# Optimization experiments

Measured on AMD Instinct MI355X. Metric: run time of the kernel, lower is better.

The kernel has to match this reference:

```python
import math
import jax, jax.numpy as jnp
from jax import lax

D_MODEL = 4096
BATCH = 1
SEQ = 8192
DEPTH = 1
DEC_BATCH = 128
DEC_SEQ = 4
PAST_LEN = 8192

MIX_WIDTH = D_MODEL
GLA_WIDTH = MIX_WIDTH // 2
SWA_WIDTH = MIX_WIDTH - GLA_WIDTH
GLA_HEADS = 4
GLA_DV = GLA_WIDTH // GLA_HEADS
GLA_DK = GLA_DV // 2
GLA_QK = GLA_HEADS * GLA_DK
GLA_LR = 16
GLA_TAU = 16.0
GLA_CHUNK = 64
HEAD_DIM = 128
SWA_HEADS = SWA_WIDTH // HEAD_DIM
SWA_KV_HEADS = 4
SWA_GROUP = SWA_HEADS // SWA_KV_HEADS
SWA_Q = SWA_HEADS * HEAD_DIM
SWA_KV = SWA_KV_HEADS * HEAD_DIM
WINDOW = 128
D_FF = 256 * ((8 * D_MODEL // 3 + 255) // 256)
CONV_W = 3
NORM_EPS = 1e-6
NEG_INF = -1e30
IN_SIZES = (GLA_QK, GLA_QK, GLA_WIDTH, GLA_WIDTH, GLA_LR, SWA_Q, SWA_KV, SWA_KV)
IN_WIDTH = sum(IN_SIZES)


def rmsnorm(x, g):
    xf = x.astype(jnp.float32)
    y = xf * lax.rsqrt(jnp.mean(xf * xf, axis=-1, keepdims=True) + NORM_EPS)
    return (y * g.astype(jnp.float32)).astype(x.dtype)


def alibi_slopes():
    return jnp.exp2(-8.0 * jnp.arange(1, SWA_HEADS + 1, dtype=jnp.float32) / SWA_HEADS)


def gla_chunked(q, k, v, log_a, s0):
    B, L, H, dk = q.shape
    dv = v.shape[-1]
    C = math.gcd(L, GLA_CHUNK)
    NC = L // C
    f32 = jnp.float32
    q = q.astype(f32).reshape(B, NC, C, H, dk)
    k = k.astype(f32).reshape(B, NC, C, H, dk)
    v = v.astype(f32).reshape(B, NC, C, H, dv)
    b = jnp.cumsum(log_a.astype(f32).reshape(B, NC, C, H, dk), axis=2)
    qg = q * jnp.exp(b)
    kg = k * jnp.exp(-b)
    causal = jnp.tril(jnp.ones((C, C), dtype=bool))
    A = jnp.einsum('bnthk,bnshk->bnhts', qg, kg)
    A = jnp.where(causal, A, 0.0)
    o_intra = jnp.einsum('bnhts,bnshv->bnthv', A, v)
    b_last = b[:, :, -1]
    kd = k * jnp.exp(b_last[:, :, None] - b)
    dS = jnp.einsum('bnshk,bnshv->bnhkv', kd, v)
    decay = jnp.exp(b_last)

    def step(S, xs):
        qg_n, dS_n, dec_n = xs
        o_n = jnp.einsum('bthk,bhkv->bthv', qg_n, S)
        S = dec_n[..., None] * S + dS_n
        return S, o_n

    xs = (jnp.moveaxis(qg, 1, 0), jnp.moveaxis(dS, 1, 0), jnp.moveaxis(decay, 1, 0))
    s_final, o_inter = lax.scan(step, s0.astype(f32), xs)
    o = o_intra + jnp.moveaxis(o_inter, 0, 1)
    return o.reshape(B, L, H, dv), s_final.astype(s0.dtype)


def sink_attention(q, k, v, dist, valid, sinks):
    slopes = alibi_slopes().reshape(SWA_KV_HEADS, SWA_GROUP)
    s = jnp.einsum('bnqhgd,bnkhd->bnhgqk', q, k,
                   preferred_element_type=jnp.float32) * (HEAD_DIM ** -0.5)
    s = s - slopes[None, None, :, :, None, None] * dist[None, :, None, None]
    s = jnp.where(valid[None, :, None, None], s, NEG_INF)
    sink = jnp.broadcast_to(
        sinks.astype(jnp.float32).reshape(SWA_KV_HEADS, SWA_GROUP)[None, None, :, :, None, None],
        s.shape[:-1] + (1,))
    p = jax.nn.softmax(jnp.concatenate([s, sink], axis=-1), axis=-1)[..., :-1]
    return jnp.einsum('bnhgqk,bnkhd->bnqhgd', p.astype(v.dtype), v)


def swa_prompt(q, k, v, sinks):
    B, L = q.shape[:2]
    W = WINDOW
    NB = L // W
    qb = q.reshape(B, NB, W, SWA_KV_HEADS, SWA_GROUP, HEAD_DIM)
    pad = jnp.zeros((B, W, SWA_KV_HEADS, HEAD_DIM), k.dtype)
    def band(t):
        prev = jnp.concatenate([pad, t], axis=1)[:, :L].reshape(B, NB, W, SWA_KV_HEADS, HEAD_DIM)
        cur = t.reshape(B, NB, W, SWA_KV_HEADS, HEAD_DIM)
        return jnp.concatenate([prev, cur], axis=2)
    kb, vb = band(k), band(v)
    blk = jnp.arange(NB)[:, None, None]
    q_pos = blk * W + jnp.arange(W)[None, :, None]
    k_pos = (blk - 1) * W + jnp.arange(2 * W)[None, None, :]
    d = q_pos - k_pos
    valid = (d >= 0) & (d <= WINDOW) & (k_pos >= 0)
    o = sink_attention(qb, kb, vb, d.astype(jnp.float32), valid, sinks)
    return o.reshape(B, L, SWA_KV_HEADS, SWA_GROUP, HEAD_DIM)


def swa_sample(q, k, v, k_buf, v_buf, sinks):
    L = q.shape[1]
    wb = k_buf.shape[1]
    kc = jnp.concatenate([k_buf.astype(k.dtype), k], axis=1)
    vc = jnp.concatenate([v_buf.astype(v.dtype), v], axis=1)
    k_pos = PAST_LEN - wb + jnp.arange(wb + L)
    q_pos = PAST_LEN + jnp.arange(L)
    d = (q_pos[:, None] - k_pos[None, :])[None]
    valid = (d >= 0) & (d <= WINDOW) & (k_pos[None, None, :] >= 0)
    o = sink_attention(q[:, None], kc[:, None], vc[:, None], d.astype(jnp.float32), valid, sinks)
    return o[:, 0], kc[:, -wb:], vc[:, -wb:]


def trunk_layer(x, c, lp, s0, kv_buf, conv_buf):
    (w_ada, b_ada, g_norm, w_in, w_a_up, b_a, g_gla, swa_sinks,
     w_o, w_up, w_conv, b_conv, w_down) = lp
    B, L, _ = x.shape
    mod = jax.nn.silu(c) @ w_ada + b_ada
    sh1, sc1, gt1, sh2, sc2, gt2 = jnp.split(mod, 6, axis=-1)

    h = rmsnorm(x, g_norm[0]) * (1.0 + sc1[:, None]) + sh1[:, None]
    proj = h @ w_in
    offs = []
    acc = 0
    for sz in IN_SIZES[:-1]:
        acc += sz
        offs.append(acc)
    gq, gk, gv, gr, ga, sq, sk, sv = jnp.split(proj, offs, axis=-1)

    log_a = jax.nn.log_sigmoid((ga @ w_a_up + b_a).astype(jnp.float32)) / GLA_TAU
    o_gla, s_new = gla_chunked(
        gq.reshape(B, L, GLA_HEADS, GLA_DK) * (GLA_DK ** -0.5),
        gk.reshape(B, L, GLA_HEADS, GLA_DK),
        gv.reshape(B, L, GLA_HEADS, GLA_DV),
        log_a.reshape(B, L, GLA_HEADS, GLA_DK), s0)
    o_gla = rmsnorm(o_gla, g_gla) * jax.nn.silu(gr.reshape(B, L, GLA_HEADS, GLA_DV))

    q = sq.reshape(B, L, SWA_KV_HEADS, SWA_GROUP, HEAD_DIM)
    k = sk.reshape(B, L, SWA_KV_HEADS, HEAD_DIM)
    v = sv.reshape(B, L, SWA_KV_HEADS, HEAD_DIM)
    if kv_buf is None:
        o_swa = swa_prompt(q, k, v, swa_sinks)
        wp = min(WINDOW, L)
        kb_new, vb_new = k[:, L - wp:], v[:, L - wp:]
    else:
        o_swa, kb_new, vb_new = swa_sample(q, k, v, kv_buf[0], kv_buf[1], swa_sinks)

    mix = jnp.concatenate([o_gla.reshape(B, L, GLA_WIDTH).astype(x.dtype),
                           o_swa.reshape(B, L, SWA_WIDTH).astype(x.dtype)], axis=-1)
    x = x + gt1[:, None] * (mix @ w_o)

    h2 = rmsnorm(x, g_norm[1]) * (1.0 + sc2[:, None]) + sh2[:, None]
    u = h2 @ w_up
    ue = jnp.concatenate([conv_buf.astype(u.dtype), u], axis=1)
    uc = b_conv
    for j in range(CONV_W):
        uc = uc + w_conv[j] * ue[:, j:j + L]
    gate, val = jnp.split(uc, 2, axis=-1)
    x = x + gt2[:, None] * ((jax.nn.silu(gate) * val) @ w_down)
    conv_new = ue[:, -(CONV_W - 1):]
    return x, s_new, kb_new, vb_new, conv_new


def setup_inputs(seed: int = 0) -> dict:
    key = jax.random.key(seed)
    ks = jax.random.split(key, 32)
    nrm = lambda k, shape, s: jax.random.normal(k, shape, jnp.float32) * s
    wb = min(WINDOW, PAST_LEN)
    F2 = 2 * D_FF
    return {
        "x_prompt": nrm(ks[0], (BATCH, SEQ, D_MODEL), 1.0),
        "x_sample": nrm(ks[1], (DEC_BATCH, DEC_SEQ, D_MODEL), 1.0),
        "c_prompt": nrm(ks[2], (BATCH, D_MODEL), 1.0),
        "c_sample": nrm(ks[3], (DEC_BATCH, D_MODEL), 1.0),
        "state_gla": nrm(ks[4], (DEPTH, DEC_BATCH, GLA_HEADS, GLA_DK, GLA_DV), 0.5),
        "state_swa_k": nrm(ks[5], (DEPTH, DEC_BATCH, wb, SWA_KV_HEADS, HEAD_DIM), 1.0),
        "state_swa_v": nrm(ks[6], (DEPTH, DEC_BATCH, wb, SWA_KV_HEADS, HEAD_DIM), 1.0),
        "state_ffn_conv": nrm(ks[7], (DEPTH, DEC_BATCH, CONV_W - 1, F2), 1.0),
        "w_ada": nrm(ks[8], (DEPTH, D_MODEL, 6 * D_MODEL), D_MODEL ** -0.5),
        "b_ada": nrm(ks[9], (DEPTH, 6 * D_MODEL), 0.02),
        "g_norm": 1.0 + nrm(ks[10], (DEPTH, 2, D_MODEL), 0.02),
        "w_in": nrm(ks[11], (DEPTH, D_MODEL, IN_WIDTH), D_MODEL ** -0.5),
        "w_a_up": nrm(ks[12], (DEPTH, GLA_LR, GLA_QK), GLA_LR ** -0.5),
        "b_a": nrm(ks[13], (DEPTH, GLA_QK), 0.1),
        "g_gla": 1.0 + nrm(ks[14], (DEPTH, GLA_DV), 0.02),
        "swa_sinks": nrm(ks[15], (DEPTH, SWA_HEADS), 0.5),
        "w_o": nrm(ks[16], (DEPTH, MIX_WIDTH, D_MODEL), MIX_WIDTH ** -0.5),
        "w_up": nrm(ks[17], (DEPTH, D_MODEL, F2), D_MODEL ** -0.5),
        "w_conv": nrm(ks[18], (DEPTH, CONV_W, F2), CONV_W ** -0.5),
        "b_conv": nrm(ks[19], (DEPTH, F2), 0.02),
        "w_down": nrm(ks[20], (DEPTH, D_FF, D_MODEL), D_FF ** -0.5),
        "g_final": 1.0 + nrm(ks[21], (D_MODEL,), 0.02),
    }


def reference(x_prompt, x_sample, c_prompt, c_sample, state_gla, state_swa_k, state_swa_v,
              state_ffn_conv, w_ada, b_ada, g_norm, w_in, w_a_up, b_a, g_gla, swa_sinks,
              w_o, w_up, w_conv, b_conv, w_down, g_final):
    yp, ys = x_prompt, x_sample
    Bp = x_prompt.shape[0]
    gla_p, kp, vp, cp = [], [], [], []
    gla_s, kss, vss, cs = [], [], [], []
    for l in range(DEPTH):
        lp = (w_ada[l], b_ada[l], g_norm[l], w_in[l], w_a_up[l], b_a[l], g_gla[l],
              swa_sinks[l], w_o[l], w_up[l], w_conv[l], b_conv[l], w_down[l])
        s0_p = jnp.zeros((Bp, GLA_HEADS, GLA_DK, GLA_DV), state_gla.dtype)
        conv0_p = jnp.zeros((Bp, CONV_W - 1, 2 * D_FF), state_ffn_conv.dtype)
        yp, s_p, k_p, v_p, c_p = trunk_layer(yp, c_prompt, lp, s0_p, None, conv0_p)
        ys, s_s, k_s, v_s, c_s = trunk_layer(ys, c_sample, lp, state_gla[l],
                                             (state_swa_k[l], state_swa_v[l]), state_ffn_conv[l])
        gla_p.append(s_p); kp.append(k_p); vp.append(v_p); cp.append(c_p)
        gla_s.append(s_s); kss.append(k_s); vss.append(v_s); cs.append(c_s)
    y_prompt = rmsnorm(yp, g_final)
    y_sample = rmsnorm(ys, g_final)
    return (y_prompt, y_sample,
            jnp.stack(gla_p), jnp.stack(kp), jnp.stack(vp), jnp.stack(cp),
            jnp.stack(gla_s), jnp.stack(kss), jnp.stack(vss), jnp.stack(cs))
```

## Files before the change

### kernel.hip

```cpp
#include <hip/hip_runtime.h>
#include <cstdio>
#include <cstdint>
namespace pg8 {
#define PG8_LAS __attribute__((address_space(3)))
typedef unsigned short bf16_t;
typedef short bf16x8 __attribute__((ext_vector_type(8)));
typedef float f32x4 __attribute__((ext_vector_type(4)));
typedef unsigned u32x4 __attribute__((ext_vector_type(4)));
constexpr int BM = 256, BK = 64, HALF = 128, HTB = HALF * BK * 2  , STAGE_BYTES = 8 * HTB, NXCD = 8, WGM = 8;

__host__ __device__ __forceinline__ int lds_byte(int r, int c) { const int st = (r >> 4) * 2 + (c >> 5), rr = r & 15, cc = c & 31, ob = rr * 64 + cc * 2; return st * 1024 + (ob ^ (((ob >> 9) & 1) << 5)); }
__host__ __device__ __forceinline__ void stage_rc(int b, int& R, int& C) { const int st = b / 1024, sb = b % 1024, swz = sb ^ (((sb >> 9) & 1) << 5); R = (st >> 1) * 16 + swz / 64; C = (st & 1) * 32 + (swz % 64) / 2; }
__host__ __device__ __forceinline__ int perm32(int rho) { const int n = rho >> 4, i = rho & 15; return 8 * (i >> 2) + 4 * n + (i & 3); }

struct Unit { int pm, pn, kt0, nt; };
struct Gemm { const bf16_t* A; const bf16_t* Bt; int M, N, K; };

struct StaticOrder {
    int nM, nN, nwg, G, c, ntk;
    __host__ __device__ void init(int M, int N, int G_, int c_, int K) { nM = M / BM; nN = N / BM; nwg = nM * nN; G = G_; c = c_; ntk = K / BK; }
    __host__ __device__ bool next(int i, Unit& u) const {
        const long L = (long)i * G + c; if (L >= nwg) return false;
        int wgid = (int)L; { const int q = nwg / NXCD, r = nwg % NXCD, xcd = wgid % NXCD, off = wgid / NXCD; wgid = (xcd < r ? xcd * (q + 1) : r * (q + 1) + (xcd - r) * q) + off; }
        const int nig = WGM * nN, gid = wgid / nig, fm = gid * WGM, gsz = (nM - fm) < WGM ? (nM - fm) : WGM;
// ... 96 lines not shown
#pragma unroll
                for (int m = 0; m < 4; ++m) { float* orow = sl + (size_t)(row0 + ai * HALF + m * 16 - 8192) * 4096 + col0;
#pragma unroll
                    for (int bj = 0; bj < 2; ++bj) { *(f32x4*)(orow + bj * HALF) = acc[ai][bj][m][0]; *(f32x4*)(orow + bj * HALF + 4) = acc[ai][bj][m][1]; } }
        }
    }
};

template <class Epi, class Sched, bool ALIGN_EPI = false, bool SP2 = false>
__device__ __forceinline__ void gemm_phase(PG8_LAS unsigned char* lds, const Gemm g, const Sched& S, const Epi& E) {
    const int tid = threadIdx.x, wid = __builtin_amdgcn_readfirstlane(tid >> 6), lane = tid & 63, wr = wid >> 2, wc = wid & 3, fr = lane & 15, fq = lane >> 4;
    const int K = g.K;
    unsigned voffA[2], voffB[2];
#pragma unroll
    for (int i = 0; i < 2; ++i) { int R, C; stage_rc(tid * 16 + i * 8192, R, C); const int Rb = Epi::PERM ? ((R & ~31) + perm32(R & 31)) : R;
        (void)R; (void)C; (void)Rb; voffA[i] = (unsigned)(tid * 16 + i * 8192); voffB[i] = voffA[i]; }
    const size_t kstep = (size_t)HTB;
    const size_t kstepB = (size_t)HTB;
    static_assert(Epi::PERM, "the pre-tiled weight copies carry the PERM row order");
    const size_t hstep = (size_t)HALF * K * 2;
    const size_t tstep = 2 * hstep;
    const unsigned ldsw = (unsigned)wid * 1024u;
    const int aoff = lds_byte(wr * 64 + fr, fq * 8), boff = lds_byte(wc * 32 + fr, fq * 8);
#define PG8_SA(b, h) (((b) * 2 + (h)) * HTB)
#define PG8_SB(b, h) ((4 + (b) * 2 + (h)) * HTB)
#define PG8_STAGE(bufoff, gbase, voff) do { _Pragma("unroll") for (int _i = 0; _i < 2; ++_i) \
        __builtin_amdgcn_global_load_lds((const unsigned*)((const char*)(gbase) + (voff)[_i]), (PG8_LAS unsigned*)(lds + (bufoff) + ldsw + _i * 8192), 16, 0, 0); } while (0)
#define PG8_LDA(dst, b, h) do { _Pragma("unroll") for (int m = 0; m < 4; ++m) _Pragma("unroll") for (int k = 0; k < 2; ++k) dst[m][k] = *(const PG8_LAS bf16x8*)(lds + PG8_SA(b, h) + aoff + m * 2048 + k * 1024); } while (0)
#define PG8_LDB(dst, b, h) do { _Pragma("unroll") for (int n = 0; n < 2; ++n) _Pragma("unroll") for (int k = 0; k < 2; ++k) dst[n][k] = *(const PG8_LAS bf16x8*)(lds + PG8_SB(b, h) + boff + n * 2048 + k * 1024); } while (0)
#define PG8_MMA(ai, bj, At, Bt) do { __builtin_amdgcn_s_setprio(1); _Pragma("unroll") for (int m = 0; m < 4; ++m) _Pragma("unroll") for (int n = 0; n < 2; ++n) _Pragma("unroll") for (int k = 0; k < 2; ++k) \
        acc[ai][bj][m][n] = __builtin_amdgcn_mfma_f32_16x16x32_bf16(Bt[n][k], At[m][k], acc[ai][bj][m][n], 0, 0, 0); __builtin_amdgcn_s_setprio(0); } while (0)
#define PG8_WAIT_V(n) asm volatile("s_waitcnt vmcnt(" #n ")" ::: "memory")
// ... 130 lines not shown
constexpr size_t O_Y = 0, O_GLA_P = 35651584, O_K_P = 36175872, O_V_P = 36241408, O_CONV_P = 36306944, O_GLA_S = 36350976, O_K_S = 103459840, O_V_S = 111848448, O_CONV_S = 120237056, O_END = 125873152;
constexpr int LDS_BYTES = 147456, LDS_SCR = 1024;

#define GAS __attribute__((address_space(1)))
#define LAS __attribute__((address_space(3)))
#define DI __device__ __forceinline__
typedef unsigned short bf16;
typedef unsigned u32x4 __attribute__((ext_vector_type(4)));
typedef unsigned u32x2 __attribute__((ext_vector_type(2)));
typedef float f32x4 __attribute__((ext_vector_type(4)));
typedef short bf16x8 __attribute__((ext_vector_type(8)));
typedef short bf16x4 __attribute__((ext_vector_type(4)));
#define LDS_WAIT() asm volatile("s_waitcnt lgkmcnt(0)" ::: "memory")
#define VM_WAIT() asm volatile("s_waitcnt vmcnt(0)" ::: "memory")
#define MFMA16(a, b, c) __builtin_amdgcn_mfma_f32_16x16x32_bf16((a), (b), (c), 0, 0, 0)
DI bf16* a_ptr(bf16* base, int row, int K, int col) { return (bf16*)((unsigned char*)base + ((size_t)(row >> 7) * (K >> 6) + (col >> 6)) * 16384 + pg8::lds_byte(row & 127, col & 63)); }
DI int opq(int x) { asm volatile("" : "+v"(x)); return x; }
DI float bf2f(unsigned v) { return __uint_as_float(v << 16); }
DI float bflo(unsigned w) { return __uint_as_float(w << 16); }
DI float bfhi(unsigned w) { return __uint_as_float(w & 0xffff0000u); }
DI unsigned pkbf(float lo, float hi) { return pg8::cvt_pk_bf16(lo, hi); }
DI float wave_sum(float v) {
#pragma unroll
    for (int o = 1; o < 64; o <<= 1) v += __shfl_xor(v, o);
    return v;
}
DI float silu_f(float x) { return x / (1.0f + __expf(-x)); }
DI float logsig16(float z) { return (fminf(z, 0.0f) - __logf(1.0f + __expf(-fabsf(z)))) * 0.0625f; }
#define XB_TMO      128
#define XB_XCNT(j)  (256  + 64 * (j))
#define XB_XSUB(j)  (1280 + 64 * (j))
// ... 80 lines not shown
            if (ok) v[kq][j] = *(const f32x4*)(W + (size_t)(k0 + 16 * kq + 4 * rg + j) * ldw + nsrc0 + 4 * c4);
            else v[kq][j] = (f32x4){0.f, 0.f, 0.f, 0.f};
        }
    const int x = 2 * (c4 & 7);
#pragma unroll
    for (int kq = 0; kq < 4; ++kq)
#pragma unroll
        for (int jn = 0; jn < 4; ++jn) {
            u32x2 w; w.x = pkbf(v[kq][0][jn], v[kq][1][jn]); w.y = pkbf(v[kq][2][jn], v[kq][3][jn]);
            const int g = 4 * kq + rg, n = 4 * c4 + jn;
            *(LAS u32x2*)(scr + n * 128 + ((g ^ x) * 8)) = w;
        }
    LDS_WAIT();
#pragma unroll
    for (int i = 0; i < 8; ++i) {
        const int n = (lane >> 3) + 8 * i, kc = lane & 7, xx = 2 * ((n >> 2) & 7);
        const u32x4 w = *(const LAS u32x4*)(scr + n * 128 + (((2 * kc) ^ xx) * 8));
        *(u32x4*)((unsigned char*)WT + wt_off(ndst0 + n, ldt, k0 + 8 * kc)) = w;
    }
    LDS_WAIT();
}
DI void tr_load(f32x4 (&v)[4][4], const float* __restrict__ W, int ldw, int k0, int nsrc0, int lane) {
    const int rg = lane >> 4, c4 = lane & 15;
#pragma unroll
    for (int kq = 0; kq < 4; ++kq)
#pragma unroll
        for (int j = 0; j < 4; ++j) v[kq][j] = *(const f32x4*)(W + (size_t)(k0 + 16 * kq + 4 * rg + j) * ldw + nsrc0 + 4 * c4);
}
DI void tr_emit(const f32x4 (&v)[4][4], bf16* __restrict__ WT, int ldt, int k0, int ndst0, LAS unsigned char* scr, int lane) {
    const int rg = lane >> 4, c4 = lane & 15, x = 2 * (c4 & 7);
#pragma unroll
    for (int kq = 0; kq < 4; ++kq)
#pragma unroll
        for (int jn = 0; jn < 4; ++jn) {
            u32x2 w; w.x = pkbf(v[kq][0][jn], v[kq][1][jn]); w.y = pkbf(v[kq][2][jn], v[kq][3][jn]);
            const int g = 4 * kq + rg, n = 4 * c4 + jn;
            *(LAS u32x2*)(scr + n * 128 + ((g ^ x) * 8)) = w;
        }
    LDS_WAIT();
#pragma unroll
    for (int i = 0; i < 8; ++i) {
        const int n = (lane >> 3) + 8 * i, kc = lane & 7, xx = 2 * ((n >> 2) & 7);
        const u32x4 w = *(const LAS u32x4*)(scr + n * 128 + (((2 * kc) ^ xx) * 8));
        *(u32x4*)((unsigned char*)WT + wt_off(ndst0 + n, ldt, k0 + 8 * kc)) = w;
    }
    LDS_WAIT();
}
DI void tr_plain2(const float* W, int K, int N, bf16* WT, int itA, int itB, LAS unsigned char* scr, int lane) {
    const int nb = N / 64, kA = itA / nb, nA = itA % nb, kB = itB / nb, nB = itB % nb;
    f32x4 va[4][4], vb[4][4];
    tr_load(va, W, N, 64 * kA, 64 * nA, lane); tr_load(vb, W, N, 64 * kB, 64 * nB, lane);
    tr_emit(va, WT, K, 64 * kA, 64 * nA, scr, lane); tr_emit(vb, WT, K, 64 * kB, 64 * nB, scr, lane);
}
DI void tr_plain(const float* W, int K, int N, bf16* WT, int it, LAS unsigned char* scr, int lane) {
    const int nb = N / 64, kb = it / nb, n = it % nb;
    tr_item(W, N, 64 * kb, 64 * n, 64, WT, K, 64 * n, scr, lane);
}
DI void tr_win(const float* W, bf16* WT, int it, LAS unsigned char* scr, int lane) {
    constexpr int nb = NINP / 64;
// ... 59 lines not shown

DI f32x4 ld4(const float* p) { return *(const f32x4*)p; }
DI f32x4 ld4(const bf16* p) { const u32x2 w = *(const u32x2*)p; return (f32x4){bflo(w.x), bfhi(w.x), bflo(w.y), bfhi(w.y)}; }
template <class T> DI void slab_reduce_row(const T* base, const float* gate, const float* slab_row, bf16* xout, int lane) {
#pragma unroll 1
    for (int j = 0; j < 16; ++j) {
        const int c = 4 * (lane + 64 * j);
        f32x4 s = *(const f32x4*)(slab_row + c);
#pragma unroll
        for (int ks = 1; ks < 8; ++ks) s += *(const f32x4*)(slab_row + (size_t)ks * 512 * 4096 + c);
        const f32x4 v = ld4(base + c) + *(const f32x4*)(gate + c) * s;
        u32x2 w; w.x = pkbf(v.x, v.y); w.y = pkbf(v.z, v.w);
        *(u32x2*)(xout + c) = w;
    }
}
DI void modnorm_row(const float* xrow, const float* g, const float* sc, const float* sh, bf16* Ob, int orow, int lane) {
    f32x4 v[16]; float s = 0.f;
#pragma unroll
    for (int j = 0; j < 16; ++j) { v[j] = *(const f32x4*)(xrow + 4 * (lane + 64 * j)); s += (v[j].x * v[j].x + v[j].y * v[j].y) + (v[j].z * v[j].z + v[j].w * v[j].w); }
    const float rstd = 1.0f / sqrtf(wave_sum(s) * (1.0f / D) + NORM_EPS);
#pragma unroll
    for (int j = 0; j < 16; ++j) {
        const int c = 4 * (lane + 64 * j);
        const f32x4 gv = *(const f32x4*)(g + c), sv = *(const f32x4*)(sc + c), hv = *(const f32x4*)(sh + c);
        const f32x4 o = (v[j] * rstd) * gv * (sv + 1.0f) + hv;
        u32x2 w; w.x = pkbf(o.x, o.y); w.y = pkbf(o.z, o.w);
        *(u32x2*)a_ptr(Ob, orow, D, c) = w;
    }
}
DI void load_row_bf(f32x4 (&v)[16], const bf16* xrow, int lane) {
#pragma unroll
    for (int j = 0; j < 8; ++j) { const u32x4 w = *(const u32x4*)(xrow + 8 * (lane + 64 * j));
        v[2 * j] = (f32x4){bflo(w.x), bfhi(w.x), bflo(w.y), bfhi(w.y)}; v[2 * j + 1] = (f32x4){bflo(w.z), bfhi(w.z), bflo(w.w), bfhi(w.w)}; }
}
DI void modnorm_row(const bf16* xrow, const float* g, const float* sc, const float* sh, bf16* Ob, int orow, int lane) {
    f32x4 v[16]; float s = 0.f;
    load_row_bf(v, xrow, lane);
#pragma unroll
    for (int j = 0; j < 16; ++j) s += (v[j].x * v[j].x + v[j].y * v[j].y) + (v[j].z * v[j].z + v[j].w * v[j].w);
    const float rstd = 1.0f / sqrtf(wave_sum(s) * (1.0f / D) + NORM_EPS);
#pragma unroll
    for (int j = 0; j < 8; ++j) {
        const int c = 8 * (lane + 64 * j);
        u32x4 w; unsigned* wp = (unsigned*)&w;
#pragma unroll
        for (int hh = 0; hh < 2; ++hh) {
            const f32x4 gv = *(const f32x4*)(g + c + 4 * hh), sv = *(const f32x4*)(sc + c + 4 * hh), hv = *(const f32x4*)(sh + c + 4 * hh);
            const f32x4 o = (v[2 * j + hh] * rstd) * gv * (sv + 1.0f) + hv;
            wp[2 * hh] = pkbf(o.x, o.y); wp[2 * hh + 1] = pkbf(o.z, o.w);
        }
        *(u32x4*)a_ptr(Ob, orow, D, c) = w;
    }
}
DI void finalnorm_row(const bf16* xrow, float* orow, const float* g, int lane) {
    f32x4 v[16]; float s = 0.f;
    load_row_bf(v, xrow, lane);
#pragma unroll
    for (int j = 0; j < 16; ++j) s += (v[j].x * v[j].x + v[j].y * v[j].y) + (v[j].z * v[j].z + v[j].w * v[j].w);
    const float rstd = 1.0f / sqrtf(wave_sum(s) * (1.0f / D) + NORM_EPS);
#pragma unroll
    for (int j = 0; j < 8; ++j) { const int c = 8 * (lane + 64 * j);
        *(f32x4*)(orow + c) = (v[2 * j] * rstd) * *(const f32x4*)(g + c); *(f32x4*)(orow + c + 4) = (v[2 * j + 1] * rstd) * *(const f32x4*)(g + c + 4); }
}

constexpr int KS_PITCH = 272, VT_PITCH = 528, SWA_KS_OFF = 0, SWA_VT_OFF = 256 * KS_PITCH;
template <int NDM>
DI void swa_group(const LAS unsigned char* Ks, const LAS unsigned char* Vt, const bf16* qptr, int ts, int ie, int kmin, float slope, float sink, int dbase, bf16* Ob, int orow, int ocol, int lane) {
    const int l15 = lane & 15, quad = lane >> 4;
    bf16x8 bq[4];
#pragma unroll
    for (int s = 0; s < 4; ++s) bq[s] = *(const bf16x8*)(qptr + 32 * s + 8 * quad);
    f32x4 sc[10];
#pragma unroll
    for (int kt = 0; kt < 10; ++kt) sc[kt] = (f32x4){0.f, 0.f, 0.f, 0.f};
#define SW_SB() __builtin_amdgcn_sched_barrier(0)
#define SW_LK(f, p) do { _Pragma("unroll") for (int i = 0; i < 8; ++i) f[i] = *(const LAS bf16x8*)(Ks + (16 * (ts + 2 * (p) + (i >> 2)) + l15) * KS_PITCH + (32 * (i & 3) + 8 * quad) * 2); } while (0)
#define SW_MK(f, p) do { _Pragma("unroll") for (int i = 0; i < 8; ++i) sc[2 * (p) + (i >> 2)] = MFMA16(f[i], bq[i & 3], sc[2 * (p) + (i >> 2)]); } while (0)
    {
        bf16x8 ka[8], kb[8];
        SW_LK(ka, 0); SW_LK(kb, 1);
        SW_SB(); SW_MK(ka, 0); SW_SB(); SW_LK(ka, 2);
        SW_SB(); SW_MK(kb, 1); SW_SB(); SW_LK(kb, 3);
// ... 32 lines not shown
        SW_LV(va, 0); SW_LV(vb, 1);
        SW_SB(); SW_MV(va, 0); SW_SB(); SW_LV(va, 2);
        SW_SB(); SW_MV(vb, 1); SW_SB(); SW_LV(vb, 3);
        SW_SB(); SW_MV(va, 2); SW_SB(); SW_LV(va, 4);
        SW_SB(); SW_MV(vb, 3);
        SW_SB(); SW_MV(va, 4); SW_SB();
    }
#undef SW_SB
#undef SW_LK
#undef SW_MK
#undef SW_LV
#undef SW_MV
#pragma unroll
    for (int dm = 0; dm < NDM; ++dm) {
        u32x2 w; w.x = pkbf(o[dm][0] * inv, o[dm][1] * inv); w.y = pkbf(o[dm][2] * inv, o[dm][3] * inv);
        *(u32x2*)a_ptr(Ob, orow, D, ocol + 16 * dm + 4 * quad) = w;
    }
}
DI float alibi_slope(int head) { return exp2f(-0.5f * (float)(head + 1)); }
DI f32x4 bf4lo(const u32x4 w) { return (f32x4){bflo(w.x), bfhi(w.x), bflo(w.y), bfhi(w.y)}; }
DI f32x4 bf4hi(const u32x4 w) { return (f32x4){bflo(w.z), bfhi(w.z), bflo(w.w), bfhi(w.w)}; }
DI void vt_store(LAS unsigned char* Vt, int c, int j0, const u32x4 w0, const u32x4 w1) {
    LAS unsigned char* vb = Vt + (8 * c) * VT_PITCH + j0 * 2;
    *(LAS unsigned*)(vb + 0 * VT_PITCH) = (w0.x & 0xffffu) | (w1.x << 16);
    *(LAS unsigned*)(vb + 1 * VT_PITCH) = (w0.x >> 16) | (w1.x & 0xffff0000u);
    *(LAS unsigned*)(vb + 2 * VT_PITCH) = (w0.y & 0xffffu) | (w1.y << 16);
    *(LAS unsigned*)(vb + 3 * VT_PITCH) = (w0.y >> 16) | (w1.y & 0xffff0000u);
    *(LAS unsigned*)(vb + 4 * VT_PITCH) = (w0.z & 0xffffu) | (w1.z << 16);
    *(LAS unsigned*)(vb + 5 * VT_PITCH) = (w0.z >> 16) | (w1.z & 0xffff0000u);
    *(LAS unsigned*)(vb + 6 * VT_PITCH) = (w0.w & 0xffffu) | (w1.w << 16);
    *(LAS unsigned*)(vb + 7 * VT_PITCH) = (w0.w >> 16) | (w1.w & 0xffff0000u);
// ... 28 lines not shown
#pragma unroll 1
        for (int ch = tid; ch < 2 * 128 * 16; ch += 512) {
            const int kv = ch >> 11, j = (ch >> 4) & 127, c = ch & 15;
            const u32x4 w = *(const u32x4*)(PROJ + (size_t)(TP - 128 + j) * NINP + (kv ? PC_SV : PC_SK) + kvh * 128 + 8 * c);
            float* o = (kv ? outV : outK) + (size_t)j * 512 + kvh * 128 + 8 * c; *(f32x4*)o = bf4lo(w); *(f32x4*)(o + 4) = bf4hi(w);
        }
    }
    __syncthreads();
    const int wave = tid >> 6, lane = tid & 63, l15 = lane & 15;
    const int g = wave >> 1, head = kvh * 4 + g;
    const float slope = alibi_slope(head), sink = sinks[head];
#pragma unroll 1
    for (int q4 = 0; q4 < 4; ++q4) {
        const int i0 = 64 * (wave & 1) + 16 * q4, ts = (i0 >> 4) < 6 ? (i0 >> 4) : 6;
        const size_t row = (size_t)128 * qb + i0 + l15;
        swa_group<8>(Ks, Vt, PROJ + row * NINP + PC_SQ + head * 128, ts, i0 + l15, qb == 0 ? 128 : 0, slope, sink, 0, MIX, (int)row, 2048 + head * 128, lane);
    }
    __syncthreads();
}
DI void swa_sample_unit(int b, int kvh, const bf16* PROJ, const float* stK, const float* stV, const float* sinks, bf16* MIX, float* outK, float* outV, LAS unsigned char* scr, int tid) {
    LAS unsigned char* Ks = scr + SWA_KS_OFF; LAS unsigned char* Vt = scr + SWA_VT_OFF;
    const size_t sbase = (size_t)b * 128 * 512 + kvh * 128;
    const size_t prow = (size_t)(TP + 4 * b);
    {
        f32x4 ka[4], kb[4];
#pragma unroll
        for (int it = 0; it < 4; ++it) { const int ch = tid + 512 * it; const float* p = stK + sbase + (size_t)(ch >> 4) * 512 + 8 * (ch & 15); ka[it] = __builtin_nontemporal_load((const f32x4*)p); kb[it] = __builtin_nontemporal_load((const f32x4*)(p + 4)); }
        f32x4 va[2][4];
#pragma unroll
        for (int it = 0; it < 2; ++it) { const int jp = tid & 63, c = (tid >> 6) + 8 * it; const float* p = stV + sbase + (size_t)(2 * jp) * 512 + 8 * c;
            va[it][0] = __builtin_nontemporal_load((const f32x4*)p); va[it][1] = __builtin_nontemporal_load((const f32x4*)(p + 4)); va[it][2] = __builtin_nontemporal_load((const f32x4*)(p + 512)); va[it][3] = __builtin_nontemporal_load((const f32x4*)(p + 516)); }
// ... 25 lines not shown
        if (tid < 256) {
            const int jp = 64 + (tid & 15), cv = tid >> 4, j0 = 2 * jp;
            u32x4 w0 = (u32x4){0u, 0u, 0u, 0u}, w1 = w0;
            if (j0 < 132) {
                const bf16* p = PROJ + (prow + (j0 - 128)) * NINP + PC_SV + kvh * 128 + 8 * cv; w0 = *(const u32x4*)p; w1 = *(const u32x4*)(p + NINP);
                float* o = outV + sbase + (size_t)(j0 - 4) * 512 + 8 * cv;
                *(f32x4*)o = bf4lo(w0); *(f32x4*)(o + 4) = bf4hi(w0); *(f32x4*)(o + 512) = bf4lo(w1); *(f32x4*)(o + 516) = bf4hi(w1);
            }
            vt_store(Vt, cv, j0, w0, w1);
        }
    }
    __syncthreads();
    const int wave = tid >> 6, lane = tid & 63, l15 = lane & 15;
    const int g = l15 >> 2, t = l15 & 3, head = kvh * 4 + g;
    const size_t row = prow + t;
    swa_group<1>(Ks, Vt, PROJ + row * NINP + PC_SQ + head * 128, 0, t, 0, alibi_slope(head), sinks[head], 16 * wave, MIX, (int)row, 2048 + head * 128 + 16 * wave, lane);
    __syncthreads();
}

constexpr int CHK_BYTES = 66560;
constexpr int GL_GA = 0, GL_PART = 4096, GL_QG = 6144, GL_KG = 6144 + 33792, GL_VTF = 6144 + 2 * 33792, GL_AM = GL_QG, GL_PITCH = 528, AM_PITCH = 144;
DI void gla_local_unit(int n, int h, const bf16* PROJ, const float* w_a_up, const float* b_a, unsigned char* CHK, unsigned char* VTF, bf16* OIA, LAS unsigned char* scr, int tid, int stop) {
    const size_t row0 = (size_t)64 * n, hn = (size_t)h * 128 + n;
    const int wave = tid >> 6, lane = tid & 63, l15 = lane & 15, quad = lane >> 4;
    LAS float* gaS = (LAS float*)(scr + GL_GA); LAS float* partS = (LAS float*)(scr + GL_PART);
    LAS float* ZS = (LAS float*)(scr + GL_VTF);
    for (int idx = tid; idx < 1024; idx += 512) gaS[idx] = bf2f(PROJ[(row0 + (idx >> 4)) * NINP + PC_GA + (idx & 15)]);
    u32x4 wv[8];
    {
        const bf16* vp = PROJ + row0 * NINP + PC_GV + h * 512 + tid;
#pragma unroll
// ... 241 lines not shown
    {
        const int t = tid >> 7;
        f32x4 o = (f32x4){0.f, 0.f, 0.f, 0.f};
#pragma unroll
        for (int g = 0; g < 4; ++g) o += *(const LAS f32x4*)(part + (g * 4 + t) * 512 + 4 * c);
        for (int s = 0; s <= t; ++s) o += *(const LAS f32x4*)(vS + s * 512 + 4 * c) * AS[t * 4 + s];
        float ss = wave_sum((o.x * o.x + o.y * o.y) + (o.z * o.z + o.w * o.w));
        if (lane == 0) red[wave] = ss;
        __syncthreads();
        const float rstd = 1.0f / sqrtf((red[2 * t] + red[2 * t + 1]) * (1.0f / 512.0f) + NORM_EPS);
        const f32x4 gg = *(const f32x4*)(g_gla + 4 * c);
        const u32x2 gr = *(const u32x2*)(PROJ + (row0 + t) * NINP + PC_GR + h * 512 + 4 * c);
        const f32x4 r4 = (f32x4){silu_f(bflo(gr.x)), silu_f(bfhi(gr.x)), silu_f(bflo(gr.y)), silu_f(bfhi(gr.y))};
        const f32x4 y = (o * rstd) * gg * r4;
        u32x2 w; w.x = pkbf(y.x, y.y); w.y = pkbf(y.z, y.w);
        *(u32x2*)a_ptr(MIX, (int)(row0 + t), D, h * 512 + 4 * c) = w;
    }
    __syncthreads();
}

DI void gla_out_unit(int n, int h, const unsigned char* CHK, const unsigned char* SPF, const bf16* OIA, const bf16* PROJ, const float* g_gla, bf16* MIX, LAS unsigned char* scr, int tid) {
    const int wave = tid >> 6, lane = tid & 63, l15 = lane & 15, quad = lane >> 4;
    const size_t hn = (size_t)h * 128 + n, row0 = (size_t)64 * n;
    LAS float* red = (LAS float*)(scr + 32768);
    bf16x8 af[4][4], ag[4][4];
    const unsigned char* sp = SPF + ((hn * 32 + 4 * wave) * 8) * 1024 + lane * 16;
#pragma unroll
    for (int vt = 0; vt < 4; ++vt)
#pragma unroll
        for (int st = 0; st < 4; ++st) { af[vt][st] = *(const bf16x8*)(sp + (vt * 8 + st) * 1024); ag[vt][st] = *(const bf16x8*)(sp + (vt * 8 + 4 + st) * 1024); }
#pragma unroll
// ... 29 lines not shown
#pragma unroll
    for (int mt = 0; mt < 4; ++mt) {
        float tot = 0.f;
#pragma unroll
        for (int w = 0; w < 8; ++w) tot += red[w * 64 + 16 * mt + l15];
        const float rstd = 1.0f / sqrtf(tot * (1.0f / 512.0f) + NORM_EPS);
        const size_t row = row0 + 16 * mt + l15;
#pragma unroll
        for (int vt = 0; vt < 4; ++vt) {
            const int col = h * 512 + 64 * wave + 16 * vt + 4 * quad;
            const f32x4 gg = *(const f32x4*)(g_gla + 64 * wave + 16 * vt + 4 * quad);
            const u32x2 gr = *(const u32x2*)(PROJ + row * NINP + PC_GR + col);
            const f32x4 r4 = (f32x4){silu_f(bflo(gr.x)), silu_f(bfhi(gr.x)), silu_f(bflo(gr.y)), silu_f(bfhi(gr.y))};
            const f32x4 y = (acc[vt][mt] * rstd) * gg * r4;
            u32x2 w; w.x = pkbf(y.x, y.y); w.y = pkbf(y.z, y.w);
            *(u32x2*)a_ptr(MIX, (int)row, D, col) = w;
        }
    }
    (void)ss;
    __syncthreads();
}

struct CRow { f32x4 g[2], v[2]; };
DI CRow crow_bf16(const bf16* p) { const u32x4 a = *(const u32x4*)p, c = *(const u32x4*)(p + FF); CRow r;
    r.g[0] = (f32x4){bflo(a.x), bfhi(a.x), bflo(a.y), bfhi(a.y)}; r.g[1] = (f32x4){bflo(a.z), bfhi(a.z), bflo(a.w), bfhi(a.w)};
    r.v[0] = (f32x4){bflo(c.x), bfhi(c.x), bflo(c.y), bfhi(c.y)}; r.v[1] = (f32x4){bflo(c.z), bfhi(c.z), bflo(c.w), bfhi(c.w)}; return r; }
DI CRow crow_f32(const float* p) { CRow r; r.g[0] = *(const f32x4*)p; r.g[1] = *(const f32x4*)(p + 4); r.v[0] = *(const f32x4*)(p + FF); r.v[1] = *(const f32x4*)(p + FF + 4); return r; }
DI CRow crow_zero() { CRow r; r.g[0] = r.g[1] = r.v[0] = r.v[1] = (f32x4){0.f, 0.f, 0.f, 0.f}; return r; }
DI void conv_seq(int strip, int row0, int nrows, const bf16* U, const void* h2, const void* h1, bool hb16, const float* wc, const float* bc, bf16* G, float* o0, int or0, float* o1, int or1, int lane) {
    const int f = 512 * strip + 8 * lane;
    if (f >= FF) return;
// ... 9 lines not shown
#pragma unroll 1
    for (int i0 = 0; i0 < nrows; i0 += 4) {
        CRow cu[4];
#pragma unroll
        for (int i = 0; i < 4; ++i) cu[i] = crow_bf16(U + (size_t)(row0 + i0 + i) * F2 + f);
#pragma unroll
        for (int i = 0; i < 4; ++i) {
            const int r = row0 + i0 + i;
            u32x4 w; unsigned* wp = (unsigned*)&w;
#pragma unroll
            for (int hh = 0; hh < 2; ++hh) {
                const f32x4 g = bg[hh] + wg[0][hh] * p2.g[hh] + wg[1][hh] * p1.g[hh] + wg[2][hh] * cu[i].g[hh];
                const f32x4 v = bv[hh] + wv[0][hh] * p2.v[hh] + wv[1][hh] * p1.v[hh] + wv[2][hh] * cu[i].v[hh];
                wp[2 * hh] = pkbf(silu_f(g.x) * v.x, silu_f(g.y) * v.y); wp[2 * hh + 1] = pkbf(silu_f(g.z) * v.z, silu_f(g.w) * v.w);
            }
            *(u32x4*)a_ptr(G, r, FF, f) = w;
            float* oc = (r == or0) ? o0 : (r == or1) ? o1 : nullptr;
            if (oc) { *(f32x4*)(oc + f) = cu[i].g[0]; *(f32x4*)(oc + f + 4) = cu[i].g[1]; *(f32x4*)(oc + FF + f) = cu[i].v[0]; *(f32x4*)(oc + FF + f + 4) = cu[i].v[1]; }
            p2 = p1; p1 = cu[i];
        }
    }
}

__global__ void __launch_bounds__(NWAVES * 64, 2) hymba_fwd(Args args) {
    extern __shared__ __attribute__((aligned(16))) unsigned char lds_raw[];
    LAS unsigned char* lds = (LAS unsigned char*)lds_raw;
    const int tid = threadIdx.x, lane = tid & 63, wave = __builtin_amdgcn_readfirstlane(tid >> 6);
    const int G = gridDim.x, bid = blockIdx.x;
    unsigned char* ws = args.ws;
    unsigned* ctl = (unsigned*)(ws + WS_CTL);
    for (int u = tid; u < LDS_SCR / 4; u += NWAVES * 64) ((LAS unsigned*)lds)[u] = 0u;
// ... 25 lines not shown
            __syncthreads();
            const int base = (int)*slot;
            if (base >= NIT) break;
#pragma unroll 1
            for (int it = base + wave; it < base + BATCH && it < NIT; it += NWAVES) {
                if (it < I_I) tr_win(args.in[I_WIN], WIN, it, ws_scr, opq(lane));
                else tr_plain(args.in[I_WO], D, D, WO, it - I_I, ws_scr, opq(lane));
            }
        }
    }
    if (IN(0) && IN(2)) xcd_barrier(bar);
    if (IN(2)) {
        for (int r = gw; r < MROWS; r += NGW) {
            const float* xr = r < TP ? xp + (size_t)r * D : xs + (size_t)(r - TP) * D;
            const float* m = MOD + (size_t)(r < TP ? 128 : ((r - TP) >> 2)) * NMOD;
            modnorm_row(xr, args.in[I_GNORM], m + 4096, m, H, r, opq(lane));
        }
    }
    SEAM(2);
    if (IN(3)) {
        pg8::Gemm g{H, WIN, MROWS, NINP, D}; pg8::StaticOrder S; S.init(MROWS, NINP, G, bid, D);
        pg8::EpiBf16 E{PROJ, NINP};
        pg8::gemm_phase<pg8::EpiBf16, pg8::StaticOrder, true, true>(scr, g, S, E);
    }
    SEAM(3);
    if (IN(4)) {
        for (int rnd = 0;; ++rnd) {
            volatile LAS unsigned* slot = (volatile LAS unsigned*)lds + 16 + (rnd & 1);
            if (tid == 0) *slot = __hip_atomic_fetch_add(ctl + CW_WORK4, 1u, __ATOMIC_RELAXED, __HIP_MEMORY_SCOPE_AGENT);
            __syncthreads();
            const int id = (int)*slot;
// ... 31 lines not shown
    SEAM(5);
    if (IN(6)) {
        for (int u = bid; u < 512; u += G) gla_out_unit(u & 127, u >> 7, CHK, SPF, OIA, PROJ, args.in[I_GGLA], MIX, scr, opq(tid));
    }
    SEAM(6);
    if (IN(7)) {
        pg8::Gemm g{MIX, WO, MROWS, D, D}; pg8::TailOrder S; S.init(G, bid, D);
        pg8::EpiResid<false> E{xp, MOD + 2 * D, X1, SLAB, D / 128};
        pg8::gemm_phase<pg8::EpiResid<false>, pg8::TailOrder, true, true>(scr, g, S, E);
    }
    SEAM(7);
    if (IN(8)) {
        for (int r = gw; r < MROWS; r += NGW) {
            const float* m = MOD + (size_t)(r < TP ? 128 : ((r - TP) >> 2)) * NMOD;
            if (r >= TP) { slab_reduce_row(xs + (size_t)(r - TP) * D, m + 2 * D, SLAB + (size_t)(r - TP) * D, X1 + (size_t)r * D, opq(lane)); VM_WAIT(); }
            modnorm_row(X1 + (size_t)r * D, args.in[I_GNORM] + D, m + 4 * D, m + 3 * D, H, r, opq(lane));
        }
    }
    SEAM(8);
    if (IN(9)) {
        constexpr int GG = 244;
        if (bid < GG || G <= GG) {
            pg8::Gemm g{H, WUP, MROWS, F2, D}; pg8::StaticOrder S; S.init(MROWS, F2, G <= GG ? G : GG, bid, D);
            pg8::EpiBf16 E{U, F2};
            pg8::gemm_phase<pg8::EpiBf16, pg8::StaticOrder, true, true>(scr, g, S, E);
        }
        if (bid >= GG || G <= GG) {
            LAS unsigned char* ws_scr = scr + wave * 8192;
            const int w0 = G <= GG ? gw : (bid - GG) * NWAVES + wave, nw = G <= GG ? NGW : (G - GG) * NWAVES;
#pragma unroll 1
            for (int it = w0; it < (FF / 64) * 64; it += nw) tr_plain(args.in[I_WDN], FF, D, WDN, it, ws_scr, opq(lane));
// ... 64 lines not shown
```

Baseline: 3.462 ms.

## Store activations row-major and gather A tiles from strided rows in GEMM

Activation producers (modnorm, SWA, GLA output, conv gate) now write plain row-major rows instead of the pre-swizzled LDS tile layout. The GEMM A-operand staging computes per-thread offsets from row/column and steps along K by BK columns. The weight transpose routines now write weights directly in the staged tile byte order with the PERM row permutation. This removes the scattered tile-address math from activation stores, at the cost of less contiguous global loads for the A operand during GEMM staging.

```diff
diff --git a/kernel.hip b/kernel.hip
--- a/kernel.hip
+++ b/kernel.hip
@@ -134,8 +134,8 @@
     unsigned voffA[2], voffB[2];
 #pragma unroll
     for (int i = 0; i < 2; ++i) { int R, C; stage_rc(tid * 16 + i * 8192, R, C); const int Rb = Epi::PERM ? ((R & ~31) + perm32(R & 31)) : R;
-        (void)R; (void)C; (void)Rb; voffA[i] = (unsigned)(tid * 16 + i * 8192); voffB[i] = voffA[i]; }
-    const size_t kstep = (size_t)HTB;
+        voffA[i] = (unsigned)(R * K + C) * 2u; (void)Rb; voffB[i] = (unsigned)(tid * 16 + i * 8192); }
+    const size_t kstep = (size_t)(BK * 2);
     const size_t kstepB = (size_t)HTB;
     static_assert(Epi::PERM, "the pre-tiled weight copies carry the PERM row order");
     const size_t hstep = (size_t)HALF * K * 2;
@@ -296,7 +296,6 @@
 #define LDS_WAIT() asm volatile("s_waitcnt lgkmcnt(0)" ::: "memory")
 #define VM_WAIT() asm volatile("s_waitcnt vmcnt(0)" ::: "memory")
 #define MFMA16(a, b, c) __builtin_amdgcn_mfma_f32_16x16x32_bf16((a), (b), (c), 0, 0, 0)
-DI bf16* a_ptr(bf16* base, int row, int K, int col) { return (bf16*)((unsigned char*)base + ((size_t)(row >> 7) * (K >> 6) + (col >> 6)) * 16384 + pg8::lds_byte(row & 127, col & 63)); }
 DI int opq(int x) { asm volatile("" : "+v"(x)); return x; }
 DI float bf2f(unsigned v) { return __uint_as_float(v << 16); }
 DI float bflo(unsigned w) { return __uint_as_float(w << 16); }
@@ -407,9 +406,10 @@
     LDS_WAIT();
 #pragma unroll
     for (int i = 0; i < 8; ++i) {
-        const int n = (lane >> 3) + 8 * i, kc = lane & 7, xx = 2 * ((n >> 2) & 7);
+        const int sub0 = ((ndst0 & 127) >> 4) * 2048, b = sub0 + i * 1024 + lane * 16; int R, C; pg8::stage_rc(b, R, C);
+        const int n = (R & ~31) + pg8::perm32(R & 31) - (ndst0 & 127), kc = C >> 3, xx = 2 * ((n >> 2) & 7);
         const u32x4 w = *(const LAS u32x4*)(scr + n * 128 + (((2 * kc) ^ xx) * 8));
-        *(u32x4*)((unsigned char*)WT + wt_off(ndst0 + n, ldt, k0 + 8 * kc)) = w;
+        *(u32x4*)((unsigned char*)WT + ((size_t)(ndst0 >> 7) * (ldt >> 6) + (k0 >> 6)) * 16384 + b) = w;
     }
     LDS_WAIT();
 }
@@ -433,9 +433,10 @@
     LDS_WAIT();
 #pragma unroll
     for (int i = 0; i < 8; ++i) {
-        const int n = (lane >> 3) + 8 * i, kc = lane & 7, xx = 2 * ((n >> 2) & 7);
+        const int sub0 = ((ndst0 & 127) >> 4) * 2048, b = sub0 + i * 1024 + lane * 16; int R, C; pg8::stage_rc(b, R, C);
+        const int n = (R & ~31) + pg8::perm32(R & 31) - (ndst0 & 127), kc = C >> 3, xx = 2 * ((n >> 2) & 7);
         const u32x4 w = *(const LAS u32x4*)(scr + n * 128 + (((2 * kc) ^ xx) * 8));
-        *(u32x4*)((unsigned char*)WT + wt_off(ndst0 + n, ldt, k0 + 8 * kc)) = w;
+        *(u32x4*)((unsigned char*)WT + ((size_t)(ndst0 >> 7) * (ldt >> 6) + (k0 >> 6)) * 16384 + b) = w;
     }
     LDS_WAIT();
 }
@@ -525,7 +526,7 @@
         *(u32x2*)(xout + c) = w;
     }
 }
-DI void modnorm_row(const float* xrow, const float* g, const float* sc, const float* sh, bf16* Ob, int orow, int lane) {
+DI void modnorm_row(const float* xrow, const float* g, const float* sc, const float* sh, bf16* orow, int lane) {
     f32x4 v[16]; float s = 0.f;
 #pragma unroll
     for (int j = 0; j < 16; ++j) { v[j] = *(const f32x4*)(xrow + 4 * (lane + 64 * j)); s += (v[j].x * v[j].x + v[j].y * v[j].y) + (v[j].z * v[j].z + v[j].w * v[j].w); }
@@ -536,7 +537,7 @@
         const f32x4 gv = *(const f32x4*)(g + c), sv = *(const f32x4*)(sc + c), hv = *(const f32x4*)(sh + c);
         const f32x4 o = (v[j] * rstd) * gv * (sv + 1.0f) + hv;
         u32x2 w; w.x = pkbf(o.x, o.y); w.y = pkbf(o.z, o.w);
-        *(u32x2*)a_ptr(Ob, orow, D, c) = w;
+        *(u32x2*)(orow + c) = w;
     }
 }
 DI void load_row_bf(f32x4 (&v)[16], const bf16* xrow, int lane) {
@@ -544,7 +545,7 @@
     for (int j = 0; j < 8; ++j) { const u32x4 w = *(const u32x4*)(xrow + 8 * (lane + 64 * j));
         v[2 * j] = (f32x4){bflo(w.x), bfhi(w.x), bflo(w.y), bfhi(w.y)}; v[2 * j + 1] = (f32x4){bflo(w.z), bfhi(w.z), bflo(w.w), bfhi(w.w)}; }
 }
-DI void modnorm_row(const bf16* xrow, const float* g, const float* sc, const float* sh, bf16* Ob, int orow, int lane) {
+DI void modnorm_row(const bf16* xrow, const float* g, const float* sc, const float* sh, bf16* orow, int lane) {
     f32x4 v[16]; float s = 0.f;
     load_row_bf(v, xrow, lane);
 #pragma unroll
@@ -560,7 +561,7 @@
             const f32x4 o = (v[2 * j + hh] * rstd) * gv * (sv + 1.0f) + hv;
             wp[2 * hh] = pkbf(o.x, o.y); wp[2 * hh + 1] = pkbf(o.z, o.w);
         }
-        *(u32x4*)a_ptr(Ob, orow, D, c) = w;
+        *(u32x4*)(orow + c) = w;
     }
 }
 DI void finalnorm_row(const bf16* xrow, float* orow, const float* g, int lane) {
@@ -576,7 +577,7 @@
 
 constexpr int KS_PITCH = 272, VT_PITCH = 528, SWA_KS_OFF = 0, SWA_VT_OFF = 256 * KS_PITCH;
 template <int NDM>
-DI void swa_group(const LAS unsigned char* Ks, const LAS unsigned char* Vt, const bf16* qptr, int ts, int ie, int kmin, float slope, float sink, int dbase, bf16* Ob, int orow, int ocol, int lane) {
+DI void swa_group(const LAS unsigned char* Ks, const LAS unsigned char* Vt, const bf16* qptr, int ts, int ie, int kmin, float slope, float sink, int dbase, bf16* optr, int lane) {
     const int l15 = lane & 15, quad = lane >> 4;
     bf16x8 bq[4];
 #pragma unroll
@@ -639,7 +640,7 @@
 #pragma unroll
     for (int dm = 0; dm < NDM; ++dm) {
         u32x2 w; w.x = pkbf(o[dm][0] * inv, o[dm][1] * inv); w.y = pkbf(o[dm][2] * inv, o[dm][3] * inv);
-        *(u32x2*)a_ptr(Ob, orow, D, ocol + 16 * dm + 4 * quad) = w;
+        *(u32x2*)(optr + 16 * dm + 4 * quad) = w;
     }
 }
 DI float alibi_slope(int head) { return exp2f(-0.5f * (float)(head + 1)); }
@@ -698,7 +699,7 @@
     for (int q4 = 0; q4 < 4; ++q4) {
         const int i0 = 64 * (wave & 1) + 16 * q4, ts = (i0 >> 4) < 6 ? (i0 >> 4) : 6;
         const size_t row = (size_t)128 * qb + i0 + l15;
-        swa_group<8>(Ks, Vt, PROJ + row * NINP + PC_SQ + head * 128, ts, i0 + l15, qb == 0 ? 128 : 0, slope, sink, 0, MIX, (int)row, 2048 + head * 128, lane);
+        swa_group<8>(Ks, Vt, PROJ + row * NINP + PC_SQ + head * 128, ts, i0 + l15, qb == 0 ? 128 : 0, slope, sink, 0, MIX + row * D + 2048 + head * 128, lane);
     }
     __syncthreads();
 }
@@ -754,7 +755,7 @@
     const int wave = tid >> 6, lane = tid & 63, l15 = lane & 15;
     const int g = l15 >> 2, t = l15 & 3, head = kvh * 4 + g;
     const size_t row = prow + t;
-    swa_group<1>(Ks, Vt, PROJ + row * NINP + PC_SQ + head * 128, 0, t, 0, alibi_slope(head), sinks[head], 16 * wave, MIX, (int)row, 2048 + head * 128 + 16 * wave, lane);
+    swa_group<1>(Ks, Vt, PROJ + row * NINP + PC_SQ + head * 128, 0, t, 0, alibi_slope(head), sinks[head], 16 * wave, MIX + row * D + 2048 + head * 128 + 16 * wave, lane);
     __syncthreads();
 }
 
@@ -1026,7 +1027,7 @@
         const f32x4 r4 = (f32x4){silu_f(bflo(gr.x)), silu_f(bfhi(gr.x)), silu_f(bflo(gr.y)), silu_f(bfhi(gr.y))};
         const f32x4 y = (o * rstd) * gg * r4;
         u32x2 w; w.x = pkbf(y.x, y.y); w.y = pkbf(y.z, y.w);
-        *(u32x2*)a_ptr(MIX, (int)(row0 + t), D, h * 512 + 4 * c) = w;
+        *(u32x2*)(MIX + (row0 + t) * D + h * 512 + 4 * c) = w;
     }
     __syncthreads();
 }
@@ -1086,7 +1087,7 @@
             const f32x4 r4 = (f32x4){silu_f(bflo(gr.x)), silu_f(bfhi(gr.x)), silu_f(bflo(gr.y)), silu_f(bfhi(gr.y))};
             const f32x4 y = (acc[vt][mt] * rstd) * gg * r4;
             u32x2 w; w.x = pkbf(y.x, y.y); w.y = pkbf(y.z, y.w);
-            *(u32x2*)a_ptr(MIX, (int)row, D, col) = w;
+            *(u32x2*)(MIX + row * D + col) = w;
         }
     }
     (void)ss;
@@ -1126,7 +1127,7 @@
                 const f32x4 v = bv[hh] + wv[0][hh] * p2.v[hh] + wv[1][hh] * p1.v[hh] + wv[2][hh] * cu[i].v[hh];
                 wp[2 * hh] = pkbf(silu_f(g.x) * v.x, silu_f(g.y) * v.y); wp[2 * hh + 1] = pkbf(silu_f(g.z) * v.z, silu_f(g.w) * v.w);
             }
-            *(u32x4*)a_ptr(G, r, FF, f) = w;
+            *(u32x4*)(G + (size_t)r * FF + f) = w;
             float* oc = (r == or0) ? o0 : (r == or1) ? o1 : nullptr;
             if (oc) { *(f32x4*)(oc + f) = cu[i].g[0]; *(f32x4*)(oc + f + 4) = cu[i].g[1]; *(f32x4*)(oc + FF + f) = cu[i].v[0]; *(f32x4*)(oc + FF + f + 4) = cu[i].v[1]; }
             p2 = p1; p1 = cu[i];
@@ -1182,7 +1183,7 @@
         for (int r = gw; r < MROWS; r += NGW) {
             const float* xr = r < TP ? xp + (size_t)r * D : xs + (size_t)(r - TP) * D;
             const float* m = MOD + (size_t)(r < TP ? 128 : ((r - TP) >> 2)) * NMOD;
-            modnorm_row(xr, args.in[I_GNORM], m + 4096, m, H, r, opq(lane));
+            modnorm_row(xr, args.in[I_GNORM], m + 4096, m, H + (size_t)r * D, opq(lane));
         }
     }
     SEAM(2);
@@ -1244,7 +1245,7 @@
         for (int r = gw; r < MROWS; r += NGW) {
             const float* m = MOD + (size_t)(r < TP ? 128 : ((r - TP) >> 2)) * NMOD;
             if (r >= TP) { slab_reduce_row(xs + (size_t)(r - TP) * D, m + 2 * D, SLAB + (size_t)(r - TP) * D, X1 + (size_t)r * D, opq(lane)); VM_WAIT(); }
-            modnorm_row(X1 + (size_t)r * D, args.in[I_GNORM] + D, m + 4 * D, m + 3 * D, H, r, opq(lane));
+            modnorm_row(X1 + (size_t)r * D, args.in[I_GNORM] + D, m + 4 * D, m + 3 * D, H + (size_t)r * D, opq(lane));
         }
     }
     SEAM(8);
```

New measurement: 3.433 ms. About the same (-0.8%).
